# Kernel optimization log

Hardware: AMD Instinct MI355X
Metric: run time of the kernel (lower is better)

Reference implementation:

```python
import math
import jax, jax.numpy as jnp
from jax import lax
import numpy as np

D_MODEL = 1024
BATCH = 32
SEQ = 256
DEPTH = 2
DEC_BATCH = 8
DEC_SEQ = 1024
PAST_LEN = 256

GRID_W = 64
ROPE_BASE = 10000.0
Q_BLOCK = 128
EPS = 1e-6
H_A = 6
DN_A = 64
DR_A = 32
DV_A = 64
Q_RANK = 384
KV_RANK = 256
H_B = 4
DH_B = 32
DV_B = 64
H_C = 4
DK_C = 48
DV_C = 96
GATE_RANK = 16
GATE_NORM = 16.0
CHUNK = 64
WIDTH_A = H_A * DV_A
WIDTH_B = H_B * DV_B
WIDTH_C = H_C * DV_C
MIX_WIDTH = WIDTH_A + WIDTH_B + WIDTH_C
D_FF = 2816
N_MOD = 9
PROJ_SPLITS = (Q_RANK, KV_RANK, DR_A, H_B * 2 * DH_B, H_B * 2 * DH_B, H_B * DV_B,
               H_C * DK_C, H_C * DK_C, H_C * DV_C, WIDTH_C, GATE_RANK, GATE_RANK)
PROJ_COLS = sum(PROJ_SPLITS)


def rmsnorm(x, g):
    xf = x.astype(jnp.float32)
    y = xf * lax.rsqrt(jnp.mean(xf * xf, axis=-1, keepdims=True) + EPS)
    return (y * g.astype(jnp.float32)).astype(x.dtype)


def modulate_norm(x, g, shift, scale):
    return rmsnorm(x, g) * (1 + scale) + shift


def swiglu(u, w13, w2):
    a, b = jnp.split(u @ w13, 2, axis=-1)
    return (jax.nn.silu(a) * b) @ w2


def grid_positions(n):
    n_rows = n // GRID_W
    rows = jnp.repeat(jnp.arange(n_rows), GRID_W)
    cols = jnp.arange(n_rows * GRID_W) % GRID_W
    return rows, cols


def rope_1d(x, pos):
    d = x.shape[-1]
    inv = ROPE_BASE ** (-jnp.arange(0, d, 2, dtype=jnp.float32) / d)
    ang = pos.astype(jnp.float32)[:, None] * inv
    shape = (ang.shape[0],) + (1,) * (x.ndim - 3) + (d // 2,)
    cos = jnp.cos(ang).reshape(shape).astype(x.dtype)
    sin = jnp.sin(ang).reshape(shape).astype(x.dtype)
    x1, x2 = x[..., : d // 2], x[..., d // 2:]
    return jnp.concatenate([x1 * cos - x2 * sin, x1 * sin + x2 * cos], axis=-1)


def axial_rope(x):
    rows, cols = grid_positions(x.shape[1])
    h = x.shape[-1] // 2
    return jnp.concatenate([rope_1d(x[..., :h], rows), rope_1d(x[..., h:], cols)], axis=-1)


def query_blocks(fn, qs):
    b, nq = qs[0].shape[:2]
    nb = nq // Q_BLOCK
    qb = tuple(a.reshape((b, nb, Q_BLOCK) + a.shape[2:]).swapaxes(0, 1) for a in qs)
    out = lax.map(lambda t: fn(*t), qb)
    return out.swapaxes(0, 1).reshape((b, nq) + out.shape[3:])


def mla_attend(q_nope, q_rope, ckv, krope, lp):
    k_nope = jnp.einsum("bkr,rhd->bkhd", ckv, lp["mla_w_uk"].reshape(KV_RANK, H_A, DN_A))
    v = jnp.einsum("bkr,rhd->bkhd", ckv, lp["mla_w_uv"].reshape(KV_RANK, H_A, DV_A))
    scale = (DN_A + DR_A) ** -0.5

    def blk(qn, qr):
        s = jnp.einsum("bqhd,bkhd->bhqk", qn, k_nope) + jnp.einsum("bqhd,bkd->bhqk", qr, krope)
        p = jax.nn.softmax(s.astype(jnp.float32) * scale, axis=-1).astype(v.dtype)
        return jnp.einsum("bhqk,bkhd->bqhd", p, v)

    return query_blocks(blk, (q_nope, q_rope))


def diff_attend(q, k, v, lp, lam_init):
    lam = (jnp.exp(jnp.sum(lp["diff_lq1"].astype(jnp.float32) * lp["diff_lk1"].astype(jnp.float32)))
           - jnp.exp(jnp.sum(lp["diff_lq2"].astype(jnp.float32) * lp["diff_lk2"].astype(jnp.float32)))
           + lam_init)
    scale = DH_B ** -0.5

    def blk(qb):
        s = jnp.einsum("bqhjd,bkhjd->bhjqk", qb, k).astype(jnp.float32) * scale
        p = jax.nn.softmax(s, axis=-1)
        a = p[:, :, 0] - lam * p[:, :, 1]
        return jnp.einsum("bhqk,bkhd->bqhd", a.astype(v.dtype), v)

    return query_blocks(blk, (q,))


def gla_chunk_scan(q, k, v, g, s0):
    b_, n, h, _ = q.shape
    nc = n // CHUNK

    def chunks(a):
        return a.reshape(b_, nc, CHUNK, h, a.shape[-1]).transpose(1, 0, 3, 2, 4).astype(jnp.float32)

    qc, kc, vc, gc = chunks(q), chunks(k), chunks(v), chunks(g)
    bcum = jnp.cumsum(gc, axis=-2)
    blast = bcum[..., -1:, :]
    qe = qc * jnp.exp(bcum)
    ke = kc * jnp.exp(-bcum)
    kd = kc * jnp.exp(blast - bcum)
    mask = jnp.tril(jnp.ones((CHUNK, CHUNK), jnp.float32))
    attn = jnp.einsum("nbhtd,nbhsd->nbhts", qe, ke) * mask
    intra = jnp.einsum("nbhts,nbhsv->nbhtv", attn, vc)
    upd = jnp.einsum("nbhsd,nbhsv->nbhdv", kd, vc)
    decay = jnp.exp(blast[..., 0, :])

    def step(s, inp):
        dec, u = inp
        return dec[..., None] * s + u, s

    s_fin, s_in = lax.scan(step, s0.astype(jnp.float32), (decay, upd))
    o = intra + jnp.einsum("nbhtd,nbhdv->nbhtv", qe, s_in)
    o = o.transpose(1, 0, 3, 2, 4).reshape(b_, n, h, v.shape[-1])
    return o.astype(v.dtype), s_fin.astype(q.dtype)


def gla_bidir(q, k, v, g_f, g_b, s_f0, s_b0):
    o_f, s_f = gla_chunk_scan(q, k, v, g_f, s_f0)
    flip = lambda a: a[:, ::-1]
    o_b, s_b = gla_chunk_scan(flip(q), flip(k), flip(v), flip(g_b), s_b0)
    return o_f + flip(o_b), s_f, s_b


def project(u, lp):
    b_, n, _ = u.shape
    offs = np.cumsum(PROJ_SPLITS)[:-1].tolist()
    (cq, ckv, krope, qb, kb, vb, qc, kc, vc, rc, glf, glb) = jnp.split(u @ lp["w_in"], offs, axis=-1)
    q_a = (rmsnorm(cq, lp["mla_q_norm"]) @ lp["mla_w_uq"]).reshape(b_, n, H_A, DN_A + DR_A)
    g_f = jax.nn.log_sigmoid((glf @ lp["gla_wg_f"] + lp["gla_bg_f"]).astype(jnp.float32)) / GATE_NORM
    g_b = jax.nn.log_sigmoid((glb @ lp["gla_wg_b"] + lp["gla_bg_b"]).astype(jnp.float32)) / GATE_NORM
    return {
        "q_nope": q_a[..., :DN_A], "q_rope": q_a[..., DN_A:],
        "ckv": rmsnorm(ckv, lp["mla_kv_norm"]), "krope": krope,
        "q_b": qb.reshape(b_, n, H_B, 2, DH_B), "k_b": kb.reshape(b_, n, H_B, 2, DH_B),
        "v_b": vb.reshape(b_, n, H_B, DV_B),
        "q_c": qc.reshape(b_, n, H_C, DK_C) * (DK_C ** -0.5), "k_c": kc.reshape(b_, n, H_C, DK_C),
        "v_c": vc.reshape(b_, n, H_C, DV_C), "r_c": rc,
        "g_f": g_f.reshape(b_, n, H_C, DK_C), "g_b": g_b.reshape(b_, n, H_C, DK_C),
    }


def merge_groups(o_a, o_b, o_c, r_c, lp, lam_init):
    b_, n = o_a.shape[:2]
    o_a = rmsnorm(o_a.reshape(b_, n, WIDTH_A), lp["mla_out_norm"])
    o_b = (rmsnorm(o_b, lp["diff_norm"]) * (1.0 - lam_init)).reshape(b_, n, WIDTH_B)
    o_c = rmsnorm(o_c, lp["gla_norm"]).reshape(b_, n, WIDTH_C) * jax.nn.silu(r_c)
    return jnp.concatenate([o_a, o_b, o_c], axis=-1) @ lp["w_out"]


def context_mixer(u, lp, lam_init):
    p = project(u, lp)
    b_, n = u.shape[:2]
    o_a = mla_attend(p["q_nope"], p["q_rope"], p["ckv"], p["krope"], lp)
    o_b = diff_attend(p["q_b"], p["k_b"], p["v_b"], lp, lam_init)
    zeros = jnp.zeros((b_, H_C, DK_C, DV_C), u.dtype)
    o_c, s_f, s_b = gla_bidir(p["q_c"], p["k_c"], p["v_c"], p["g_f"], p["g_b"], zeros, zeros)
    out = merge_groups(o_a, o_b, o_c, p["r_c"], lp, lam_init)
    ctx = (p["ckv"], p["krope"], p["k_b"].reshape(b_, n, H_B, 2 * DH_B), p["v_b"], s_f, s_b)
    return out, ctx


def latent_mixer(u, lp, lam_init, ctx):
    ckv_c, krope_c, kb_c, vb_c, sf_c, sb_c = ctx
    p = project(u, lp)
    q_rope = axial_rope(p["q_rope"])
    krope = axial_rope(p["krope"][:, :, None, :])[:, :, 0]
    o_a = mla_attend(p["q_nope"], q_rope, jnp.concatenate([ckv_c, p["ckv"]], axis=1),
                     jnp.concatenate([krope_c, krope], axis=1), lp)
    k_all = jnp.concatenate([kb_c.reshape(kb_c.shape[:3] + (2, DH_B)), axial_rope(p["k_b"])], axis=1)
    v_all = jnp.concatenate([vb_c, p["v_b"]], axis=1)
    o_b = diff_attend(axial_rope(p["q_b"]), k_all, v_all, lp, lam_init)
    o_c, _, _ = gla_bidir(p["q_c"], p["k_c"], p["v_c"], p["g_f"], p["g_b"], sf_c, sb_c)
    return merge_groups(o_a, o_b, o_c, p["r_c"], lp, lam_init), None


def trunk_layer(x, mod, lp, mixer_fn):
    sh1, sc1, g1, sh2, sc2, g2, sh3, sc3, g3 = jnp.split(mod, N_MOD, axis=-1)
    x = x + 0.5 * g1 * swiglu(modulate_norm(x, lp["norm_ffn1"], sh1, sc1), lp["ffn1_w13"], lp["ffn1_w2"])
    mixed, aux = mixer_fn(modulate_norm(x, lp["norm_mix"], sh2, sc2))
    x = x + g2 * mixed
    x = x + 0.5 * g3 * swiglu(modulate_norm(x, lp["norm_ffn2"], sh3, sc3), lp["ffn2_w13"], lp["ffn2_w2"])
    return x, aux


def setup_inputs(seed: int = 0) -> dict:
    key = jax.random.key(seed)
    ks = iter(jax.random.split(key, 48))

    def nrm(shape, scale):
        return jax.random.normal(next(ks), shape, jnp.float32) * scale

    def gain(shape):
        return 1.0 + nrm(shape, 0.05)

    L, D = DEPTH, D_MODEL
    return {
        "x_prompt": nrm((BATCH, SEQ, D), 1.0),
        "x_sample": nrm((DEC_BATCH, DEC_SEQ, D), 1.0),
        "cache_mla_ckv": nrm((DEC_BATCH, L, PAST_LEN, KV_RANK), 1.0),
        "cache_mla_krope": nrm((DEC_BATCH, L, PAST_LEN, DR_A), 1.0),
        "cache_diff_k": nrm((DEC_BATCH, L, PAST_LEN, H_B, 2 * DH_B), 1.0),
        "cache_diff_v": nrm((DEC_BATCH, L, PAST_LEN, H_B, DV_B), 1.0),
        "state_gla_fwd": nrm((DEC_BATCH, L, H_C, DK_C, DV_C), 0.5),
        "state_gla_bwd": nrm((DEC_BATCH, L, H_C, DK_C, DV_C), 0.5),
        "c": nrm((DEC_BATCH, D), 1.0),
        "c_ctx": nrm((D,), 1.0),
        "w_mod": nrm((L, D, N_MOD * D), 0.5 * D ** -0.5),
        "b_mod": nrm((L, N_MOD * D), 0.02),
        "norm_ffn1": gain((L, D)),
        "ffn1_w13": nrm((L, D, 2 * D_FF), D ** -0.5),
        "ffn1_w2": nrm((L, D_FF, D), D_FF ** -0.5),
        "norm_mix": gain((L, D)),
        "w_in": nrm((L, D, PROJ_COLS), D ** -0.5),
        "mla_q_norm": gain((L, Q_RANK)),
        "mla_w_uq": nrm((L, Q_RANK, H_A * (DN_A + DR_A)), Q_RANK ** -0.5),
        "mla_kv_norm": gain((L, KV_RANK)),
        "mla_w_uk": nrm((L, KV_RANK, H_A * DN_A), KV_RANK ** -0.5),
        "mla_w_uv": nrm((L, KV_RANK, H_A * DV_A), KV_RANK ** -0.5),
        "mla_out_norm": gain((L, WIDTH_A)),
        "diff_lq1": nrm((L, DH_B), 0.1),
        "diff_lk1": nrm((L, DH_B), 0.1),
        "diff_lq2": nrm((L, DH_B), 0.1),
# ... rest of the reference not shown
```

## Files before the change

kernel.hip:

```cpp
#include <hip/hip_runtime.h>
#include <hip/hip_cooperative_groups.h>
#include <cstdio>
#include <cstdint>
namespace cg = cooperative_groups;
#ifndef PROBE_MIXER2
#define PROBE_MIXER2 0
#endif
#ifndef PROBE_SYNC2
#define PROBE_SYNC2 0
#endif
namespace pg8 {
#define PG8_LAS __attribute__((address_space(3)))
typedef unsigned short bf16_t;
typedef short bf16x8 __attribute__((ext_vector_type(8)));
typedef float f32x4 __attribute__((ext_vector_type(4)));
typedef unsigned u32x4 __attribute__((ext_vector_type(4)));
constexpr int BM = 256, BK = 64, HALF = 128, HTB = HALF * BK * 2  , STAGE_BYTES = 8 * HTB, NXCD = 8, WGM = 8;

__host__ __device__ __forceinline__ int lds_byte(int r, int c) { const int st = (r >> 4) * 2 + (c >> 5), rr = r & 15, cc = c & 31, ob = rr * 64 + cc * 2; return st * 1024 + (ob ^ (((ob >> 9) & 1) << 5)); }
__host__ __device__ __forceinline__ void stage_rc(int b, int& R, int& C) { const int st = b / 1024, sb = b % 1024, swz = sb ^ (((sb >> 9) & 1) << 5); R = (st >> 1) * 16 + swz / 64; C = (st & 1) * 32 + (swz % 64) / 2; }
__host__ __device__ __forceinline__ int perm32(int rho) { const int n = rho >> 4, i = rho & 15; return 8 * (i >> 2) + 4 * n + (i & 3); }

struct Unit { int pm, pn; };
struct Gemm { const bf16_t* A; const bf16_t* Bt; int M, N, K; };

struct StaticOrder {
    int nM, nN, nwg, G, c;
    __host__ __device__ void init(int M, int N, int G_, int c_) { nM = M / BM; nN = N / BM; nwg = nM * nN; G = G_; c = c_; }
    __host__ __device__ bool next(int i, Unit& u) const {
        const long L = (long)i * G + c; if (L >= nwg) return false;
        int wgid = (int)L; { const int q = nwg / NXCD, r = nwg % NXCD, xcd = wgid % NXCD, off = wgid / NXCD; wgid = (xcd < r ? xcd * (q + 1) : r * (q + 1) + (xcd - r) * q) + off; }
        const int nig = WGM * nN, gid = wgid / nig, fm = gid * WGM, gsz = (nM - fm) < WGM ? (nM - fm) : WGM;
        u.pm = fm + ((wgid % nig) % gsz); u.pn = (wgid % nig) / gsz; return true;
    }
    __device__ __forceinline__ void a_ready(const Unit&) const {}
    __device__ __forceinline__ void done(const Unit&) const {}
};

__device__ __forceinline__ unsigned cvt_pk_bf16(float lo, float hi) { unsigned r; asm volatile("v_cvt_pk_bf16_f32 %0, %1, %2" : "=v"(r) : "v"(lo), "v"(hi)); return r; }
struct EpiSwiglu {
    static constexpr bool PERM = true, AFTER_DRAIN = false;
    bf16_t* O; int ldc;
    __device__ __forceinline__ void operator()(const f32x4 (&acc)[2][2][4][2], const Unit& u, int wr, int wc, int fr, int fq) const {
        const int row0 = u.pm * BM + wr * 64 + fr; const int col0 = u.pn * HALF + wc * 32 + 8 * fq;
#pragma unroll
        for (int ai = 0; ai < 2; ++ai)
#pragma unroll
            for (int m = 0; m < 4; ++m) {
                bf16_t* rowp = O + (size_t)(row0 + ai * HALF + m * 16) * ldc + col0;
                float r[8];
#pragma unroll
                for (int n = 0; n < 2; ++n)
#pragma unroll
                    for (int e = 0; e < 4; ++e) { const float a = acc[ai][0][m][n][e], b = acc[ai][1][m][n][e];
                        const float s = a * __builtin_amdgcn_rcpf(1.0f + __builtin_amdgcn_exp2f(-1.4426950408889634f * a)); r[n * 4 + e] = s * b; }
                u32x4 w; w.x = cvt_pk_bf16(r[0], r[1]); w.y = cvt_pk_bf16(r[2], r[3]); w.z = cvt_pk_bf16(r[4], r[5]); w.w = cvt_pk_bf16(r[6], r[7]);
                *(u32x4*)rowp = w;
            }
    }
};
struct EpiResid {
    static constexpr bool PERM = false, AFTER_DRAIN = false;
// ... 395 lines not shown
    l_ = l_ * alpha + ps; m_ = mn;
#pragma unroll
    for (int dt = 0; dt < 4; ++dt) O[dt] = O[dt] * alpha;
#pragma unroll
    for (int kb = 0; kb < 2; ++kb) {
        v4u pw; pw.x = pk2(s[2 * kb][0], s[2 * kb][1]); pw.y = pk2(s[2 * kb][2], s[2 * kb][3]); pw.z = pk2(s[2 * kb + 1][0], s[2 * kb + 1][1]); pw.w = pk2(s[2 * kb + 1][2], s[2 * kb + 1][3]);
        const bf16x8 pf = __builtin_bit_cast(bf16x8, pw);
#pragma unroll
        for (int dt = 0; dt < 4; ++dt) {
            LAS const unsigned char* vp = Vt + (32 * kb + 4 * g + (r >> 2)) * vstr + (16 * dt + 4 * (r & 3)) * 2;
            const s16x4 lo = vtr(vp), hi = vtr(vp + 16 * vstr);
            const bf16x8 vf = {lo[0], lo[1], lo[2], lo[3], hi[0], hi[1], hi[2], hi[3]};
            O[dt] = mfma16(vf, pf, O[dt]);
        }
    }
}

constexpr int KSTR_A = 208, VSTR = 144, KSTR_B = 144;
constexpr int ATT_K_OFF = 0, ATT_V_OFF = 16384;

__device__ __forceinline__ void mla_unit(Frame& F, int l, bool lat, int b, int h, int qt) {
    unsigned char* ws = F.ws; const bf16* QA = (const bf16*)(ws + WS_QA); const bf16* KNV = (const bf16*)(ws + WS_KNV); const bf16* KR = (const bf16*)(ws + WS_KR); bf16* MIX = (bf16*)(ws + WS_U);
    const int tok0 = lat ? MCTX + b * 1024 + qt * 128 : b * 256 + qt * 128, keyrow0 = lat ? MCTX + b * 1280 : b * 256, NK = lat ? 1280 : 256;
    const int lane = F.lane, r = lane & 15, g = lane >> 4; const int trow = tok0 + 16 * F.wave + r;
    bf16x8 qf[3];
#pragma unroll
    for (int ks = 0; ks < 3; ++ks) qf[ks] = *(const bf16x8*)(QA + (size_t)trow * 768 + h * 96 + 32 * ks + 8 * g);
    if (lat) {
        const float* R = (const float*)(ws + WS_ROPE); const int t = qt * 128 + 16 * F.wave + r; const int pos = g < 2 ? (t >> 6) : (t & 63);
        const v4u me = __builtin_bit_cast(v4u, qf[2]); v4u pa; float o[8];
#pragma unroll
        for (int d = 0; d < 4; ++d) pa[d] = (unsigned)__shfl_xor((int)me[d], 16);
#pragma unroll
        for (int i = 0; i < 8; ++i) { const float x = (i & 1) ? bfhi(me[i >> 1]) : bflo(me[i >> 1]), xp = (i & 1) ? bfhi(pa[i >> 1]) : bflo(pa[i >> 1]);
            const float c = R[(pos * 8 + i) * 2], s = R[(pos * 8 + i) * 2 + 1]; o[i] = (g & 1) ? (xp * s + x * c) : (x * c - xp * s); }
        v4u w; w.x = pk2(o[0], o[1]); w.y = pk2(o[2], o[3]); w.z = pk2(o[4], o[5]); w.w = pk2(o[6], o[7]); qf[2] = __builtin_bit_cast(bf16x8, w);
    }
    float m_ = -1e30f, l_ = 0.f; f32x4 O[4];
#pragma unroll
    for (int dt = 0; dt < 4; ++dt) O[dt] = (f32x4){0.f, 0.f, 0.f, 0.f};
    LAS unsigned char* Kt = F.lds + ATT_K_OFF; LAS unsigned char* Vt = F.lds + ATT_V_OFF;
    const float sl2 = 0.10206207261596575f * 1.4426950408889634f;
    for (int k0 = 0; k0 < NK; k0 += 64) {
        __syncthreads();
        for (int c = F.tid; c < 1280; c += NTHR) {
            if (c < 512) { const int row = c >> 3, ch = c & 7; *(LAS v4u*)(Kt + row * KSTR_A + ch * 16) = *(const v4u*)(KNV + (size_t)(keyrow0 + k0 + row) * 768 + h * 64 + ch * 8); }
            else if (c < 768) { const int cc = c - 512, row = cc >> 2, ch = cc & 3; *(LAS v4u*)(Kt + row * KSTR_A + 128 + ch * 16) = *(const v4u*)(KR + (size_t)(keyrow0 + k0 + row) * 32 + ch * 8); }
            else { const int cc = c - 768, row = cc >> 3, ch = cc & 7; *(LAS v4u*)(Vt + row * VSTR + ch * 16) = *(const v4u*)(KNV + (size_t)(keyrow0 + k0 + row) * 768 + 384 + h * 64 + ch * 8); }
        }
        __syncthreads();
        attn_tile<3>(qf, Kt, KSTR_A, Vt, VSTR, sl2, m_, l_, O, lane);
    }
    const float il = 1.0f / l_;
#pragma unroll
    for (int dt = 0; dt < 4; ++dt) { v2u o; o.x = pk2(O[dt][0] * il, O[dt][1] * il); o.y = pk2(O[dt][2] * il, O[dt][3] * il);
        *(v2u*)(MIX + (size_t)trow * 1024 + h * 64 + 16 * dt + 4 * g) = o; }
}

__device__ __forceinline__ void diff_unit(Frame& F, int l, bool lat, int b, int h, int qt) {
    unsigned char* ws = F.ws; const bf16* QB = (const bf16*)(ws + WS_QB); const bf16* KB = (const bf16*)(ws + WS_KB); const bf16* VB = (const bf16*)(ws + WS_VB); bf16* MIX = (bf16*)(ws + WS_U);
    const int tok0 = lat ? MCTX + b * 1024 + qt * 128 : b * 256 + qt * 128, keyrow0 = lat ? MCTX + b * 1280 : b * 256, NK = lat ? 1280 : 256;
    const int lane = F.lane, r = lane & 15, g = lane >> 4; const int trow = tok0 + 16 * F.wave + r;
    bf16x8 q0[1], q1[1];
    q0[0] = *(const bf16x8*)(QB + (size_t)trow * 256 + h * 64 + 8 * g); q1[0] = *(const bf16x8*)(QB + (size_t)trow * 256 + h * 64 + 32 + 8 * g);
    float m0 = -1e30f, l0 = 0.f, m1 = -1e30f, l1 = 0.f; f32x4 O0[4], O1[4];
#pragma unroll
    for (int dt = 0; dt < 4; ++dt) { O0[dt] = (f32x4){0.f, 0.f, 0.f, 0.f}; O1[dt] = (f32x4){0.f, 0.f, 0.f, 0.f}; }
    LAS unsigned char* Kt = F.lds + ATT_K_OFF; LAS unsigned char* Vt = F.lds + ATT_V_OFF;
    const float sl2 = 0.17677669529663687f * 1.4426950408889634f;
    for (int k0 = 0; k0 < NK; k0 += 64) {
        __syncthreads();
        for (int c = F.tid; c < 1024; c += NTHR) {
            if (c < 512) { const int row = c >> 3, ch = c & 7; *(LAS v4u*)(Kt + row * KSTR_B + ch * 16) = *(const v4u*)(KB + (size_t)(keyrow0 + k0 + row) * 256 + h * 64 + ch * 8); }
            else { const int cc = c - 512, row = cc >> 3, ch = cc & 7; *(LAS v4u*)(Vt + row * VSTR + ch * 16) = *(const v4u*)(VB + (size_t)(keyrow0 + k0 + row) * 256 + h * 64 + ch * 8); }
        }
        __syncthreads();
        attn_tile<1>(q0, Kt, KSTR_B, Vt, VSTR, sl2, m0, l0, O0, lane);
        attn_tile<1>(q1, Kt + 64, KSTR_B, Vt, VSTR, sl2, m1, l1, O1, lane);
    }
    float d1 = 0.f, d2 = 0.f;
    #pragma unroll 4
    for (int i = 0; i < 32; ++i) { d1 += F.in[I_LQ1][l * 32 + i] * F.in[I_LK1][l * 32 + i]; d2 += F.in[I_LQ2][l * 32 + i] * F.in[I_LK2][l * 32 + i]; }
    const float lam = expf(d1) - expf(d2) + (l == 0 ? 0.2f : (0.8f - 0.6f * 0.7408182206817179f));
    const float i0 = 1.0f / l0, i1 = lam / l1;
#pragma unroll
    for (int dt = 0; dt < 4; ++dt) { v2u o; o.x = pk2(O0[dt][0] * i0 - O1[dt][0] * i1, O0[dt][1] * i0 - O1[dt][1] * i1); o.y = pk2(O0[dt][2] * i0 - O1[dt][2] * i1, O0[dt][3] * i0 - O1[dt][3] * i1);
        *(v2u*)(MIX + (size_t)trow * 1024 + 384 + h * 64 + 16 * dt + 4 * g) = o; }
}

constexpr int GL_GS = 0, GL_QE = 12288, GL_KE = 21504, GL_KDT = 30720, GL_VT = 37632, GL_ST = 51456, GL_AT = 65280, GL_STR = 144;
__device__ __forceinline__ void gla_unit(Frame& F, int l, bool lat, int b, int h, int dir) {
    unsigned char* ws = F.ws; const bf16* P = (const bf16*)(ws + WS_PH); bf16* MIX = (bf16*)(ws + WS_U); bf16* OCB = (bf16*)(ws + WS_OCB);
    const int N = lat ? 1024 : 256, nc = N / 64, tokbase = lat ? MCTX + b * 1024 : b * 256;
    const int lane = F.lane, r = lane & 15, g = lane >> 4, w = F.wave, tid = F.tid;
    LAS float* GS = (LAS float*)(F.lds + GL_GS);
    LAS unsigned char* QE = F.lds + GL_QE; LAS unsigned char* KE = F.lds + GL_KE; LAS unsigned char* KDT = F.lds + GL_KDT; LAS unsigned char* VT = F.lds + GL_VT; LAS unsigned char* ST = F.lds + GL_ST; LAS unsigned char* AT = F.lds + GL_AT;
    const float* wg = F.in[dir ? I_WGB : I_WGF] + l * 16 * 192; const float* bg = F.in[dir ? I_BGB : I_BGF] + l * 192;
    __syncthreads();
    for (int i = tid; i < (64 + 64 + 96) * 12; i += NTHR) { const int row = i / 12, c = i % 12; LAS unsigned char* base = row < 64 ? QE + row * GL_STR : (row < 128 ? KE + (row - 64) * GL_STR : ST + (row - 128) * GL_STR);
        *(LAS unsigned*)(base + 96 + c * 4) = 0u; }
    f32x4 S[3];
#pragma unroll
    for (int dt = 0; dt < 3; ++dt) S[dt] = (f32x4){0.f, 0.f, 0.f, 0.f};
    if (lat && w < 6) { const float* s0 = F.in[dir ? I_SB : I_SF] + (size_t)((b * 2 + l) * 4 + h) * 4608;
#pragma unroll
        for (int dt = 0; dt < 3; ++dt)
#pragma unroll
            for (int j = 0; j < 4; ++j) S[dt][j] = s0[(16 * dt + 4 * g + j) * 96 + 16 * w + r]; }
    if (w < 6) {
#pragma unroll
        for (int dt = 0; dt < 3; ++dt) { v2u o; o.x = pk2(S[dt][0], S[dt][1]); o.y = pk2(S[dt][2], S[dt][3]); *(LAS v2u*)(ST + (16 * w + r) * GL_STR + (16 * dt + 4 * g) * 2) = o; }
    }
    for (int c = 0; c < nc; ++c) {
        __syncthreads();
        for (int i = tid; i < 3072; i += NTHR) { const int s = i / 48, d = i % 48; const int pi = 64 * c + s; const int tok = tokbase + (dir ? N - 1 - pi : pi);
            const bf16* gl = P + (size_t)tok * PCOLS + PC_GLF + dir * 16; float x = bg[h * 48 + d];
#pragma unroll
            for (int q = 0; q < 16; ++q) x += bf2f(gl[q]) * wg[q * 192 + h * 48 + d];
            const float ls = fminf(x, 0.f) - log1pf(__expf(-fabsf(x)));
            GS[s * 48 + d] = ls * (1.0f / 16.0f); }
        __syncthreads();
        if (tid < 48) { float a = 0.f; for (int s = 0; s < 64; ++s) { a += GS[s * 48 + tid]; GS[s * 48 + tid] = a; } }
        __syncthreads();
        for (int i = tid; i < 3072; i += NTHR) { const int s = i / 48, d = i % 48; const int pi = 64 * c + s; const int tok = tokbase + (dir ? N - 1 - pi : pi);
            const float bc = GS[s * 48 + d], bl = GS[63 * 48 + d];
            const float qv = bf2f(P[(size_t)tok * PCOLS + PC_GQ + h * 48 + d]) * 0.14433756729740643f, kv = bf2f(P[(size_t)tok * PCOLS + PC_GK + h * 48 + d]);
            *(LAS bf16*)(QE + s * GL_STR + d * 2) = f2bf(qv * __expf(bc)); *(LAS bf16*)(KE + s * GL_STR + d * 2) = f2bf(kv * __expf(-bc)); *(LAS bf16*)(KDT + d * GL_STR + s * 2) = f2bf(kv * __expf(bl - bc)); }
        for (int i = tid; i < 6144; i += NTHR) { const int s = i / 96, v = i % 96; const int pi = 64 * c + s; const int tok = tokbase + (dir ? N - 1 - pi : pi);
            *(LAS bf16*)(VT + v * GL_STR + s * 2) = P[(size_t)tok * PCOLS + PC_GV + h * 96 + v]; }
        __syncthreads();
#pragma unroll
        for (int tl = 0; tl < 2; ++tl) { const int tile = 2 * w + tl, ti = tile >> 2, si = tile & 3; f32x4 cc = (f32x4){0.f, 0.f, 0.f, 0.f};
#pragma unroll
            for (int ks = 0; ks < 2; ++ks) { const bf16x8 a = *(LAS const bf16x8*)(KE + (16 * si + r) * GL_STR + (32 * ks + 8 * g) * 2); const bf16x8 bq = *(LAS const bf16x8*)(QE + (16 * ti + r) * GL_STR + (32 * ks + 8 * g) * 2); cc = mfma16(a, bq, cc); }
            const int tq = 16 * ti + r; float o[4];
#pragma unroll
            for (int j = 0; j < 4; ++j) o[j] = (16 * si + 4 * g + j <= tq) ? cc[j] : 0.f;
            v2u ow; ow.x = pk2(o[0], o[1]); ow.y = pk2(o[2], o[3]); *(LAS v2u*)(AT + tq * GL_STR + (16 * si + 4 * g) * 2) = ow; }
        if (w < 6) {
#pragma unroll
            for (int dt = 0; dt < 3; ++dt) { f32x4 u = (f32x4){0.f, 0.f, 0.f, 0.f};
#pragma unroll
                for (int ks = 0; ks < 2; ++ks) { const bf16x8 a = *(LAS const bf16x8*)(KDT + (16 * dt + r) * GL_STR + (32 * ks + 8 * g) * 2); const bf16x8 bv = *(LAS const bf16x8*)(VT + (16 * w + r) * GL_STR + (32 * ks + 8 * g) * 2); u = mfma16(a, bv, u); }
#pragma unroll
                for (int j = 0; j < 4; ++j) S[dt][j] = __expf(GS[63 * 48 + 16 * dt + 4 * g + j]) * S[dt][j] + u[j]; }
        }
        __syncthreads();
#pragma unroll
        for (int tl = 0; tl < 3; ++tl) { const int tile = w + 8 * tl, ti = tile / 6, vi = tile % 6; f32x4 cc = (f32x4){0.f, 0.f, 0.f, 0.f};
#pragma unroll
            for (int ks = 0; ks < 2; ++ks) { const bf16x8 a = *(LAS const bf16x8*)(VT + (16 * vi + r) * GL_STR + (32 * ks + 8 * g) * 2); const bf16x8 bq = *(LAS const bf16x8*)(AT + (16 * ti + r) * GL_STR + (32 * ks + 8 * g) * 2); cc = mfma16(a, bq, cc); }
#pragma unroll
            for (int ks = 0; ks < 2; ++ks) { const bf16x8 a = *(LAS const bf16x8*)(ST + (16 * vi + r) * GL_STR + (32 * ks + 8 * g) * 2); const bf16x8 bq = *(LAS const bf16x8*)(QE + (16 * ti + r) * GL_STR + (32 * ks + 8 * g) * 2); cc = mfma16(a, bq, cc); }
            const int pi = 64 * c + 16 * ti + r; const int tok = tokbase + (dir ? N - 1 - pi : pi);
            v2u ow; ow.x = pk2(cc[0], cc[1]); ow.y = pk2(cc[2], cc[3]);
            bf16* dst = dir ? OCB + (size_t)tok * 384 + h * 96 + 16 * vi + 4 * g : MIX + (size_t)tok * 1024 + 640 + h * 96 + 16 * vi + 4 * g;
            *(v2u*)dst = ow; }
        __syncthreads();
        if (w < 6) {
#pragma unroll
            for (int dt = 0; dt < 3; ++dt) { v2u o; o.x = pk2(S[dt][0], S[dt][1]); o.y = pk2(S[dt][2], S[dt][3]); *(LAS v2u*)(ST + (16 * w + r) * GL_STR + (16 * dt + 4 * g) * 2) = o; }
        }
    }
    if (!lat && w < 6) { float* so = F.out + (dir ? O_SB : O_SF) + (size_t)((b * 2 + l) * 4 + h) * 4608;
#pragma unroll
        for (int dt = 0; dt < 3; ++dt)
#pragma unroll
            for (int j = 0; j < 4; ++j) so[(16 * dt + 4 * g + j) * 96 + 16 * w + r] = S[dt][j]; }
}

constexpr int NU_GL = 64, NU_ML = 384, NU_DL = 256, NU_GC = 256, NU_MC = 384, NU_DC = 256, NU_ALL = NU_GL + NU_ML + NU_DL + NU_GC + NU_MC + NU_DC;
__device__ __forceinline__ void mixer_phase(Frame& F, int l, int rep) {
    LAS int* us = (LAS int*)(F.lds + 140000);
    unsigned* ctr = (unsigned*)(F.ws + WS_CTL) + 64 * l + 256 * rep;
    for (;;) {
        __syncthreads();
        if (F.tid == 0) *us = (int)atomicAdd(ctr, 1u);
        __syncthreads();
        int u = *us; if (u >= NU_ALL) break;
        int type, lat, b, h, x;
        if (u < NU_GL) { type = 0; lat = 1; b = u >> 3; h = (u >> 1) & 3; x = u & 1; }
        else if ((u -= NU_GL) < NU_ML) { type = 1; lat = 1; b = u / 48; const int rr = u % 48; h = rr >> 3; x = rr & 7; }
        else if ((u -= NU_ML) < NU_DL) { type = 2; lat = 1; b = u >> 5; const int rr = u & 31; h = rr >> 3; x = rr & 7; }
        else if ((u -= NU_DL) < NU_GC) { type = 0; lat = 0; b = u >> 3; h = (u >> 1) & 3; x = u & 1; }
        else if ((u -= NU_GC) < NU_MC) { type = 1; lat = 0; b = u / 12; const int rr = u % 12; h = rr >> 1; x = rr & 1; }
        else { u -= NU_MC; type = 2; lat = 0; b = u >> 3; const int rr = u & 7; h = rr >> 1; x = rr & 1; }
// ... 121 lines not shown
    F.in = kin; F.out = (float*)kin[N_IN]; F.ws = (unsigned char*)kin[N_IN + 1];
    unsigned char* ws = F.ws;
    float* X = F.out + O_X;
    volatile LAS unsigned* bst = (volatile LAS unsigned*)(F.lds + 140032);
    if (F.tid < 2) bst[F.tid] = 0u;
    __syncthreads();
    XcdBarrier xbar = xcd_barrier_post((unsigned*)(ws + WS_CTL + 65536), bst);
    bf16* U = (bf16*)(ws + WS_U); bf16* PH = (bf16*)(ws + WS_PH);
    const float* MOD = (const float*)(ws + WS_MOD);
    const int bx = (int)blockIdx.x;

#pragma unroll 1
    for (int st = 0; st < 28; ++st) {
        const int l = st / 14, k = st % 14;
        { int t = threadIdx.x; asm volatile("" : "+v"(t)); F.tid = t; F.lane = t & 63; F.wave = __builtin_amdgcn_readfirstlane(t >> 6); F.gw = blockIdx.x * NWAVES + F.wave;
          asm volatile("" : "+s"(kin)); F.in = kin; F.out = (float*)kin[N_IN]; X = F.out + O_X;
          unsigned char* w2 = (unsigned char*)kin[N_IN + 1]; asm volatile("" : "+s"(w2)); F.ws = w2; ws = w2; U = (bf16*)(ws + WS_U); PH = (bf16*)(ws + WS_PH); MOD = (const float*)(ws + WS_MOD); }
        const float* modl = MOD + (size_t)l * 9 * 9216;
        const bool first = (l == 0 && k <= 3);
        const float* xc = first ? F.in[I_XP] : X; const float* xl = first ? F.in[I_XS] : X + (size_t)MCTX * D;
        if (k == 0) { prep_phase(F, l); }
        else if (k == 1 || k == 4 || k == 11) { const int ni = k == 1 ? 0 : (k == 4 ? 1 : 2);
            norm_phase(F, xc, xl, F.in[k == 1 ? I_NF1 : (k == 4 ? I_NMIX : I_NF2)] + l * D, modl, ni, U); }
        else if (k == 2 || k == 12) { pg8::Gemm g{U, (const bf16*)(ws + (k == 2 ? WS_WT13A : WS_WT13B)), MTOK, 2 * DFF, D}; pg8::StaticOrder S; S.init(MTOK, 2 * DFF, F.G, bx); pg8::EpiSwiglu E{PH, DFF};
            pg8::gemm_phase<pg8::EpiSwiglu, pg8::StaticOrder, true, true>(F.lds, g, S, E); }
        else if (k == 3 || k == 10 || k == 13) {
            const bf16* A = k == 10 ? U : PH; const bf16* Bt = (const bf16*)(ws + (k == 3 ? WS_WT2A : (k == 10 ? WS_WTOUT : WS_WT2B))); const int K = k == 10 ? D : DFF;
            const int gi = k == 3 ? 2 : (k == 10 ? 5 : 8); const float gs = k == 10 ? 1.0f : 0.5f;
            pg8::Gemm g{A, Bt, MTOK, D, K}; pg8::StaticOrder S; S.init(MTOK, D, F.G, bx); pg8::EpiResid E{xc, xl, X, modl + gi * 1024, gs};
            pg8::gemm_phase<pg8::EpiResid, pg8::StaticOrder, true, true>(F.lds, g, S, E); }
        else if (k == 5 || k == 7) {
            const int nj = k == 7 ? 2 : 1;
#pragma unroll 1
            for (int j = 0; j < nj; ++j) {
                const bf16* A = k == 5 ? U : (const bf16*)(ws + (j == 0 ? WS_CQN : WS_CKV)); const bf16* Bt = (const bf16*)(ws + (k == 5 ? WS_WTIN : (j == 0 ? WS_WTUQ : WS_WTUKV)));
                bf16* O = k == 5 ? PH : (bf16*)(ws + (j == 0 ? WS_QA : WS_KNV));
                const int M = (k == 7 && j == 1) ? NKEYROWS : MTOK, N = k == 5 ? PCOLS : 768, K = k == 5 ? D : (j == 0 ? 384 : 256);
                pg8::Gemm g{A, Bt, M, N, K}; pg8::StaticOrder S; S.init(M, N, F.G, (bx + 64 * j) % F.G); pg8::EpiBf16P E{O, N};
                pg8::gemm_phase<pg8::EpiBf16P, pg8::StaticOrder, true, true>(F.lds, g, S, E); } }
        else if (k == 6) postproj_phase(F, l);
        else if (k == 8) { mixer_phase(F, l, 0);
#if PROBE_MIXER2
            xcd_barrier(xbar); mixer_phase(F, l, 1);
#endif
        }
        else merge_phase(F, l);
        if (st == 0) grid.sync(); else xcd_barrier(xbar);
    }
    final_norm_phase(F, X, F.in[I_FNORM]);
}

extern "C" void kernel_launch(void* const* d_in, const int* in_sizes, int n_in, void* d_out, int out_size, void* d_ws, size_t ws_size, hipStream_t stream) {
    static int grid = 0;
    if (grid == 0) {
        if (n_in != N_IN || ws_size < WS_END) { fprintf(stderr, "kernel_launch: unexpected n_in %d or ws_size %zu\n", n_in, ws_size); grid = -1; return; }
        int dev = 0, cus = 0, per_cu = 0;
        (void)hipGetDevice(&dev); (void)hipDeviceGetAttribute(&cus, hipDeviceAttributeMultiprocessorCount, dev);
        if (hipFuncSetAttribute((const void*)mega_fwd, hipFuncAttributeMaxDynamicSharedMemorySize, LDS_BYTES) != hipSuccess) fprintf(stderr, "kernel_launch: hipFuncSetAttribute failed\n");
        if (hipOccupancyMaxActiveBlocksPerMultiprocessor(&per_cu, (const void*)mega_fwd, NTHR, LDS_BYTES) != hipSuccess || per_cu < 1) { fprintf(stderr, "kernel_launch: occupancy query gave %d\n", per_cu); per_cu = 1; }
        (void)hipGetLastError();
        grid = cus * per_cu;
    }
    if (grid < 0) return;
    (void)hipMemsetAsync((char*)d_ws + WS_CTL, 0, 131072, stream);
    Args a{};
    for (int i = 0; i < N_IN; ++i) a.in[i] = (const float*)d_in[i];
    a.out = (float*)d_out; a.ws = (unsigned char*)d_ws;
    void* kargs[] = {&a};
    hipError_t e = hipLaunchCooperativeKernel((const void*)mega_fwd, dim3(grid), dim3(NTHR), kargs, LDS_BYTES, stream);
    if (e != hipSuccess) fprintf(stderr, "kernel_launch: cooperative launch failed: %s (grid %d)\n", hipGetErrorString(e), grid);
// ... 2 lines not shown
```

Measured before the change: 2.557 ms.

## Prefetch attention KV tiles into registers and restructure GLA chunk staging

MLA and DiffAttn units now hold each thread's next K/V tile in registers, loading it from global memory while the current tile is processed, so the staging loop loses its per-element index math and its load latency. The GLA unit stages raw q/k/v/gate rows into LDS with register prefetch of the next chunk, and caches the gate weights in registers. It replaces the single-thread serial cumsum with a two-level parallel prefix scan, reads V through transposed LDS loads instead of a separate transposed copy, and skips MFMAs for fully masked tiles. The bf16 pack uses a builtin conversion instead of inline asm, and probe macros (off by default) are added. The new scheme raises register pressure and LDS layout complexity.

```diff
diff --git a/kernel.hip b/kernel.hip
--- a/kernel.hip
+++ b/kernel.hip
@@ -9,6 +9,12 @@
 #ifndef PROBE_SYNC2
 #define PROBE_SYNC2 0
 #endif
+#ifndef PROBE_G13
+#define PROBE_G13 0
+#endif
+#ifndef PROBE_BAR2
+#define PROBE_BAR2 0
+#endif
 namespace pg8 {
 #define PG8_LAS __attribute__((address_space(3)))
 typedef unsigned short bf16_t;
@@ -37,7 +43,8 @@
     __device__ __forceinline__ void done(const Unit&) const {}
 };
 
-__device__ __forceinline__ unsigned cvt_pk_bf16(float lo, float hi) { unsigned r; asm volatile("v_cvt_pk_bf16_f32 %0, %1, %2" : "=v"(r) : "v"(lo), "v"(hi)); return r; }
+typedef float f32x2_cv __attribute__((ext_vector_type(2))); typedef __bf16 bf16x2_cv __attribute__((ext_vector_type(2)));
+__device__ __forceinline__ unsigned cvt_pk_bf16(float lo, float hi) { f32x2_cv v = {lo, hi}; bf16x2_cv b = __builtin_convertvector(v, bf16x2_cv); return __builtin_bit_cast(unsigned, b); }
 struct EpiSwiglu {
     static constexpr bool PERM = true, AFTER_DRAIN = false;
     bf16_t* O; int ldc;
@@ -479,7 +486,14 @@
 __device__ __forceinline__ void mla_unit(Frame& F, int l, bool lat, int b, int h, int qt) {
     unsigned char* ws = F.ws; const bf16* QA = (const bf16*)(ws + WS_QA); const bf16* KNV = (const bf16*)(ws + WS_KNV); const bf16* KR = (const bf16*)(ws + WS_KR); bf16* MIX = (bf16*)(ws + WS_U);
     const int tok0 = lat ? MCTX + b * 1024 + qt * 128 : b * 256 + qt * 128, keyrow0 = lat ? MCTX + b * 1280 : b * 256, NK = lat ? 1280 : 256;
-    const int lane = F.lane, r = lane & 15, g = lane >> 4; const int trow = tok0 + 16 * F.wave + r;
+    const int lane = F.lane, r = lane & 15, g = lane >> 4, tid = F.tid; const int trow = tok0 + 16 * F.wave + r;
+    LAS unsigned char* Kt = F.lds + ATT_K_OFF; LAS unsigned char* Vt = F.lds + ATT_V_OFF;
+    const bf16* s0 = KNV + (size_t)(keyrow0 + (tid >> 3)) * 768 + h * 64 + (tid & 7) * 8; LAS unsigned char* d0 = Kt + (tid >> 3) * KSTR_A + (tid & 7) * 16;
+    const bf16* s1; LAS unsigned char* d1; size_t st1;
+    if (tid < 256) { s1 = KR + (size_t)(keyrow0 + (tid >> 2)) * 32 + (tid & 3) * 8; d1 = Kt + (tid >> 2) * KSTR_A + 128 + (tid & 3) * 16; st1 = 64 * 32; }
+    else { const int cc = tid - 256; s1 = KNV + (size_t)(keyrow0 + (cc >> 3)) * 768 + 384 + h * 64 + (cc & 7) * 8; d1 = Vt + (cc >> 3) * VSTR + (cc & 7) * 16; st1 = 64 * 768; }
+    const int c2 = (tid & 255) + 256; const bf16* s2 = KNV + (size_t)(keyrow0 + (c2 >> 3)) * 768 + 384 + h * 64 + (c2 & 7) * 8; LAS unsigned char* d2 = Vt + (c2 >> 3) * VSTR + (c2 & 7) * 16;
+    v4u p0 = *(const v4u*)s0, p1 = *(const v4u*)s1, p2 = *(const v4u*)s2;
     bf16x8 qf[3];
 #pragma unroll
     for (int ks = 0; ks < 3; ++ks) qf[ks] = *(const bf16x8*)(QA + (size_t)trow * 768 + h * 96 + 32 * ks + 8 * g);
@@ -496,16 +510,12 @@
     float m_ = -1e30f, l_ = 0.f; f32x4 O[4];
 #pragma unroll
     for (int dt = 0; dt < 4; ++dt) O[dt] = (f32x4){0.f, 0.f, 0.f, 0.f};
-    LAS unsigned char* Kt = F.lds + ATT_K_OFF; LAS unsigned char* Vt = F.lds + ATT_V_OFF;
     const float sl2 = 0.10206207261596575f * 1.4426950408889634f;
     for (int k0 = 0; k0 < NK; k0 += 64) {
         __syncthreads();
-        for (int c = F.tid; c < 1280; c += NTHR) {
-            if (c < 512) { const int row = c >> 3, ch = c & 7; *(LAS v4u*)(Kt + row * KSTR_A + ch * 16) = *(const v4u*)(KNV + (size_t)(keyrow0 + k0 + row) * 768 + h * 64 + ch * 8); }
-            else if (c < 768) { const int cc = c - 512, row = cc >> 2, ch = cc & 3; *(LAS v4u*)(Kt + row * KSTR_A + 128 + ch * 16) = *(const v4u*)(KR + (size_t)(keyrow0 + k0 + row) * 32 + ch * 8); }
-            else { const int cc = c - 768, row = cc >> 3, ch = cc & 7; *(LAS v4u*)(Vt + row * VSTR + ch * 16) = *(const v4u*)(KNV + (size_t)(keyrow0 + k0 + row) * 768 + 384 + h * 64 + ch * 8); }
-        }
-        __syncthreads();
+        *(LAS v4u*)d0 = p0; *(LAS v4u*)d1 = p1; if (tid < 256) *(LAS v4u*)d2 = p2;
+        __syncthreads();
+        if (k0 + 64 < NK) { s0 += 64 * 768; s1 += st1; s2 += 64 * 768; p0 = *(const v4u*)s0; p1 = *(const v4u*)s1; p2 = *(const v4u*)s2; }
         attn_tile<3>(qf, Kt, KSTR_A, Vt, VSTR, sl2, m_, l_, O, lane);
     }
     const float il = 1.0f / l_;
@@ -517,42 +527,61 @@
 __device__ __forceinline__ void diff_unit(Frame& F, int l, bool lat, int b, int h, int qt) {
     unsigned char* ws = F.ws; const bf16* QB = (const bf16*)(ws + WS_QB); const bf16* KB = (const bf16*)(ws + WS_KB); const bf16* VB = (const bf16*)(ws + WS_VB); bf16* MIX = (bf16*)(ws + WS_U);
     const int tok0 = lat ? MCTX + b * 1024 + qt * 128 : b * 256 + qt * 128, keyrow0 = lat ? MCTX + b * 1280 : b * 256, NK = lat ? 1280 : 256;
-    const int lane = F.lane, r = lane & 15, g = lane >> 4; const int trow = tok0 + 16 * F.wave + r;
+    const int lane = F.lane, r = lane & 15, g = lane >> 4, tid = F.tid; const int trow = tok0 + 16 * F.wave + r;
+    LAS unsigned char* Kt = F.lds + ATT_K_OFF; LAS unsigned char* Vt = F.lds + ATT_V_OFF;
+    const bf16* s0 = KB + (size_t)(keyrow0 + (tid >> 3)) * 256 + h * 64 + (tid & 7) * 8; LAS unsigned char* d0 = Kt + (tid >> 3) * KSTR_B + (tid & 7) * 16;
+    const bf16* s1 = VB + (size_t)(keyrow0 + (tid >> 3)) * 256 + h * 64 + (tid & 7) * 8; LAS unsigned char* d1 = Vt + (tid >> 3) * VSTR + (tid & 7) * 16;
+    v4u p0 = *(const v4u*)s0, p1 = *(const v4u*)s1;
     bf16x8 q0[1], q1[1];
     q0[0] = *(const bf16x8*)(QB + (size_t)trow * 256 + h * 64 + 8 * g); q1[0] = *(const bf16x8*)(QB + (size_t)trow * 256 + h * 64 + 32 + 8 * g);
     float m0 = -1e30f, l0 = 0.f, m1 = -1e30f, l1 = 0.f; f32x4 O0[4], O1[4];
 #pragma unroll
     for (int dt = 0; dt < 4; ++dt) { O0[dt] = (f32x4){0.f, 0.f, 0.f, 0.f}; O1[dt] = (f32x4){0.f, 0.f, 0.f, 0.f}; }
-    LAS unsigned char* Kt = F.lds + ATT_K_OFF; LAS unsigned char* Vt = F.lds + ATT_V_OFF;
     const float sl2 = 0.17677669529663687f * 1.4426950408889634f;
     for (int k0 = 0; k0 < NK; k0 += 64) {
         __syncthreads();
-        for (int c = F.tid; c < 1024; c += NTHR) {
-            if (c < 512) { const int row = c >> 3, ch = c & 7; *(LAS v4u*)(Kt + row * KSTR_B + ch * 16) = *(const v4u*)(KB + (size_t)(keyrow0 + k0 + row) * 256 + h * 64 + ch * 8); }
-            else { const int cc = c - 512, row = cc >> 3, ch = cc & 7; *(LAS v4u*)(Vt + row * VSTR + ch * 16) = *(const v4u*)(VB + (size_t)(keyrow0 + k0 + row) * 256 + h * 64 + ch * 8); }
-        }
-        __syncthreads();
+        *(LAS v4u*)d0 = p0; *(LAS v4u*)d1 = p1;
+        __syncthreads();
+        if (k0 + 64 < NK) { s0 += 64 * 256; s1 += 64 * 256; p0 = *(const v4u*)s0; p1 = *(const v4u*)s1; }
         attn_tile<1>(q0, Kt, KSTR_B, Vt, VSTR, sl2, m0, l0, O0, lane);
         attn_tile<1>(q1, Kt + 64, KSTR_B, Vt, VSTR, sl2, m1, l1, O1, lane);
     }
-    float d1 = 0.f, d2 = 0.f;
-    #pragma unroll 4
-    for (int i = 0; i < 32; ++i) { d1 += F.in[I_LQ1][l * 32 + i] * F.in[I_LK1][l * 32 + i]; d2 += F.in[I_LQ2][l * 32 + i] * F.in[I_LK2][l * 32 + i]; }
-    const float lam = expf(d1) - expf(d2) + (l == 0 ? 0.2f : (0.8f - 0.6f * 0.7408182206817179f));
+    float d1_ = 0.f, d2_ = 0.f;
+#pragma unroll 4
+    for (int i = 0; i < 32; ++i) { d1_ += F.in[I_LQ1][l * 32 + i] * F.in[I_LK1][l * 32 + i]; d2_ += F.in[I_LQ2][l * 32 + i] * F.in[I_LK2][l * 32 + i]; }
+    const float lam = expf(d1_) - expf(d2_) + (l == 0 ? 0.2f : (0.8f - 0.6f * 0.7408182206817179f));
     const float i0 = 1.0f / l0, i1 = lam / l1;
 #pragma unroll
     for (int dt = 0; dt < 4; ++dt) { v2u o; o.x = pk2(O0[dt][0] * i0 - O1[dt][0] * i1, O0[dt][1] * i0 - O1[dt][1] * i1); o.y = pk2(O0[dt][2] * i0 - O1[dt][2] * i1, O0[dt][3] * i0 - O1[dt][3] * i1);
         *(v2u*)(MIX + (size_t)trow * 1024 + 384 + h * 64 + 16 * dt + 4 * g) = o; }
 }
 
-constexpr int GL_GS = 0, GL_QE = 12288, GL_KE = 21504, GL_KDT = 30720, GL_VT = 37632, GL_ST = 51456, GL_AT = 65280, GL_STR = 144;
+constexpr int GL_RQ = 0, GL_RK = 6144, GL_RV = 12288, GL_RG = 25600, GL_T = 27648, GL_BL = 29184, GL_QE = 29440, GL_KE = 38656, GL_KDT = 47872, GL_ST = 54784, GL_AT = 68608, GL_STR = 144, GL_VSTR = 208;
 __device__ __forceinline__ void gla_unit(Frame& F, int l, bool lat, int b, int h, int dir) {
     unsigned char* ws = F.ws; const bf16* P = (const bf16*)(ws + WS_PH); bf16* MIX = (bf16*)(ws + WS_U); bf16* OCB = (bf16*)(ws + WS_OCB);
     const int N = lat ? 1024 : 256, nc = N / 64, tokbase = lat ? MCTX + b * 1024 : b * 256;
     const int lane = F.lane, r = lane & 15, g = lane >> 4, w = F.wave, tid = F.tid;
-    LAS float* GS = (LAS float*)(F.lds + GL_GS);
-    LAS unsigned char* QE = F.lds + GL_QE; LAS unsigned char* KE = F.lds + GL_KE; LAS unsigned char* KDT = F.lds + GL_KDT; LAS unsigned char* VT = F.lds + GL_VT; LAS unsigned char* ST = F.lds + GL_ST; LAS unsigned char* AT = F.lds + GL_AT;
-    const float* wg = F.in[dir ? I_WGB : I_WGF] + l * 16 * 192; const float* bg = F.in[dir ? I_BGB : I_BGF] + l * 192;
+    LAS unsigned char* L = F.lds;
+    LAS float* T = (LAS float*)(L + GL_T); LAS float* BL = (LAS float*)(L + GL_BL);
+    LAS unsigned char* QE = L + GL_QE; LAS unsigned char* KE = L + GL_KE; LAS unsigned char* KDT = L + GL_KDT; LAS unsigned char* ST = L + GL_ST; LAS unsigned char* AT = L + GL_AT; LAS unsigned char* RV = L + GL_RV;
+    int soff[4]; int doff[4]; int srow[4];
+#pragma unroll
+    for (int i = 0; i < 4; ++i) { const int id = (tid + 512 * i) % 1664; const int s = id / 26, j = id % 26; srow[i] = s;
+        if (j < 6) { soff[i] = PC_GQ + h * 48 + 8 * j; doff[i] = GL_RQ + s * 96 + 16 * j; }
+        else if (j < 12) { soff[i] = PC_GK + h * 48 + 8 * (j - 6); doff[i] = GL_RK + s * 96 + 16 * (j - 6); }
+        else if (j < 24) { soff[i] = PC_GV + h * 96 + 8 * (j - 12); doff[i] = GL_RV + s * GL_VSTR + 16 * (j - 12); }
+        else { soff[i] = PC_GLF + dir * 16 + 8 * (j - 24); doff[i] = GL_RG + s * 32 + 16 * (j - 24); } }
+    v4u pre[4];
+#define GLA_LOAD(c) do { _Pragma("unroll") for (int i = 0; i < 4; ++i) { const int pi = 64 * (c) + srow[i]; const int tok = tokbase + (dir ? N - 1 - pi : pi); pre[i] = *(const v4u*)(P + (size_t)tok * PCOLS + soff[i]); } } while (0)
+    GLA_LOAD(0);
+    const int d = tid % 48, sg = tid / 48;
+    float wgr[16]; float bgd = 0.f;
+    if (tid < 384) { const float* wg = F.in[dir ? I_WGB : I_WGF] + l * 16 * 192 + h * 48 + d; bgd = F.in[dir ? I_BGB : I_BGF][l * 192 + h * 48 + d];
+#pragma unroll
+        for (int q = 0; q < 16; ++q) wgr[q] = wg[q * 192]; }
+    else {
+#pragma unroll
+        for (int q = 0; q < 16; ++q) wgr[q] = 0.f; }
     __syncthreads();
     for (int i = tid; i < (64 + 64 + 96) * 12; i += NTHR) { const int row = i / 12, c = i % 12; LAS unsigned char* base = row < 64 ? QE + row * GL_STR : (row < 128 ? KE + (row - 64) * GL_STR : ST + (row - 128) * GL_STR);
         *(LAS unsigned*)(base + 96 + c * 4) = 0u; }
@@ -564,61 +593,80 @@
         for (int dt = 0; dt < 3; ++dt)
 #pragma unroll
             for (int j = 0; j < 4; ++j) S[dt][j] = s0[(16 * dt + 4 * g + j) * 96 + 16 * w + r]; }
-    if (w < 6) {
-#pragma unroll
-        for (int dt = 0; dt < 3; ++dt) { v2u o; o.x = pk2(S[dt][0], S[dt][1]); o.y = pk2(S[dt][2], S[dt][3]); *(LAS v2u*)(ST + (16 * w + r) * GL_STR + (16 * dt + 4 * g) * 2) = o; }
-    }
     for (int c = 0; c < nc; ++c) {
         __syncthreads();
-        for (int i = tid; i < 3072; i += NTHR) { const int s = i / 48, d = i % 48; const int pi = 64 * c + s; const int tok = tokbase + (dir ? N - 1 - pi : pi);
-            const bf16* gl = P + (size_t)tok * PCOLS + PC_GLF + dir * 16; float x = bg[h * 48 + d];
-#pragma unroll
-            for (int q = 0; q < 16; ++q) x += bf2f(gl[q]) * wg[q * 192 + h * 48 + d];
-            const float ls = fminf(x, 0.f) - log1pf(__expf(-fabsf(x)));
-            GS[s * 48 + d] = ls * (1.0f / 16.0f); }
-        __syncthreads();
-        if (tid < 48) { float a = 0.f; for (int s = 0; s < 64; ++s) { a += GS[s * 48 + tid]; GS[s * 48 + tid] = a; } }
-        __syncthreads();
-        for (int i = tid; i < 3072; i += NTHR) { const int s = i / 48, d = i % 48; const int pi = 64 * c + s; const int tok = tokbase + (dir ? N - 1 - pi : pi);
-            const float bc = GS[s * 48 + d], bl = GS[63 * 48 + d];
-            const float qv = bf2f(P[(size_t)tok * PCOLS + PC_GQ + h * 48 + d]) * 0.14433756729740643f, kv = bf2f(P[(size_t)tok * PCOLS + PC_GK + h * 48 + d]);
-            *(LAS bf16*)(QE + s * GL_STR + d * 2) = f2bf(qv * __expf(bc)); *(LAS bf16*)(KE + s * GL_STR + d * 2) = f2bf(kv * __expf(-bc)); *(LAS bf16*)(KDT + d * GL_STR + s * 2) = f2bf(kv * __expf(bl - bc)); }
-        for (int i = tid; i < 6144; i += NTHR) { const int s = i / 96, v = i % 96; const int pi = 64 * c + s; const int tok = tokbase + (dir ? N - 1 - pi : pi);
-            *(LAS bf16*)(VT + v * GL_STR + s * 2) = P[(size_t)tok * PCOLS + PC_GV + h * 96 + v]; }
+        if (w < 6) {
+#pragma unroll
+            for (int dt = 0; dt < 3; ++dt) { v2u o; o.x = pk2(S[dt][0], S[dt][1]); o.y = pk2(S[dt][2], S[dt][3]); *(LAS v2u*)(ST + (16 * w + r) * GL_STR + (16 * dt + 4 * g) * 2) = o; }
+        }
+#pragma unroll
+        for (int i = 0; i < 4; ++i) if (i < 3 || tid < 128) *(LAS v4u*)(L + doff[i]) = pre[i];
+        __syncthreads();
+        if (c + 1 < nc) GLA_LOAD(c + 1);
+        float pfx[8];
+        if (tid < 384) {
+#pragma unroll
+            for (int i = 0; i < 8; ++i) { const LAS unsigned* gp = (const LAS unsigned*)(L + GL_RG + (8 * sg + i) * 32); float x = bgd;
+#pragma unroll
+                for (int q = 0; q < 8; ++q) { const unsigned wv = gp[q]; x += bflo(wv) * wgr[2 * q] + bfhi(wv) * wgr[2 * q + 1]; }
+                const float ls = (fminf(x, 0.f) - log1pf(__expf(-fabsf(x)))) * (1.0f / 16.0f);
+                pfx[i] = i == 0 ? ls : pfx[i - 1] + ls; }
+            T[sg * 48 + d] = pfx[7];
+        }
+        __syncthreads();
+        if (tid < 384) {
+            float off = 0.f, tot = 0.f;
+#pragma unroll
+            for (int q = 0; q < 8; ++q) { const float t = T[q * 48 + d]; tot += t; off += q < sg ? t : 0.f; }
+            if (sg == 0) BL[d] = tot;
+            unsigned kd[4]; float kdv[8];
+#pragma unroll
+            for (int i = 0; i < 8; ++i) { const int s = 8 * sg + i; const float bc = pfx[i] + off;
+                const float qv = bf2f(*(const LAS bf16*)(L + GL_RQ + s * 96 + d * 2)) * 0.14433756729740643f, kv = bf2f(*(const LAS bf16*)(L + GL_RK + s * 96 + d * 2));
+                *(LAS bf16*)(QE + s * GL_STR + d * 2) = f2bf(qv * __expf(bc)); *(LAS bf16*)(KE + s * GL_STR + d * 2) = f2bf(kv * __expf(-bc)); kdv[i] = kv * __expf(tot - bc); }
+#pragma unroll
+            for (int i = 0; i < 4; ++i) kd[i] = pk2(kdv[2 * i], kdv[2 * i + 1]);
+            *(LAS v4u*)(KDT + d * GL_STR + sg * 16) = (v4u){kd[0], kd[1], kd[2], kd[3]};
+        }
         __syncthreads();
 #pragma unroll
         for (int tl = 0; tl < 2; ++tl) { const int tile = 2 * w + tl, ti = tile >> 2, si = tile & 3; f32x4 cc = (f32x4){0.f, 0.f, 0.f, 0.f};
-#pragma unroll
-            for (int ks = 0; ks < 2; ++ks) { const bf16x8 a = *(LAS const bf16x8*)(KE + (16 * si + r) * GL_STR + (32 * ks + 8 * g) * 2); const bf16x8 bq = *(LAS const bf16x8*)(QE + (16 * ti + r) * GL_STR + (32 * ks + 8 * g) * 2); cc = mfma16(a, bq, cc); }
+            if (si <= ti) {
+#pragma unroll
+                for (int ks = 0; ks < 2; ++ks) { const bf16x8 a = *(LAS const bf16x8*)(KE + (16 * si + r) * GL_STR + (32 * ks + 8 * g) * 2); const bf16x8 bq = *(LAS const bf16x8*)(QE + (16 * ti + r) * GL_STR + (32 * ks + 8 * g) * 2); cc = mfma16(a, bq, cc); }
+            }
             const int tq = 16 * ti + r; float o[4];
 #pragma unroll
             for (int j = 0; j < 4; ++j) o[j] = (16 * si + 4 * g + j <= tq) ? cc[j] : 0.f;
             v2u ow; ow.x = pk2(o[0], o[1]); ow.y = pk2(o[2], o[3]); *(LAS v2u*)(AT + tq * GL_STR + (16 * si + 4 * g) * 2) = ow; }
         if (w < 6) {
+            bf16x8 bv[2];
+#pragma unroll
+            for (int ks = 0; ks < 2; ++ks) { LAS const unsigned char* vp = RV + (32 * ks + 8 * g + (r >> 2)) * GL_VSTR + (16 * w + 4 * (r & 3)) * 2; const s16x4 lo = vtr(vp), hi = vtr(vp + 4 * GL_VSTR);
+                bv[ks] = (bf16x8){lo[0], lo[1], lo[2], lo[3], hi[0], hi[1], hi[2], hi[3]}; }
 #pragma unroll
             for (int dt = 0; dt < 3; ++dt) { f32x4 u = (f32x4){0.f, 0.f, 0.f, 0.f};
 #pragma unroll
-                for (int ks = 0; ks < 2; ++ks) { const bf16x8 a = *(LAS const bf16x8*)(KDT + (16 * dt + r) * GL_STR + (32 * ks + 8 * g) * 2); const bf16x8 bv = *(LAS const bf16x8*)(VT + (16 * w + r) * GL_STR + (32 * ks + 8 * g) * 2); u = mfma16(a, bv, u); }
-#pragma unroll
-                for (int j = 0; j < 4; ++j) S[dt][j] = __expf(GS[63 * 48 + 16 * dt + 4 * g + j]) * S[dt][j] + u[j]; }
+                for (int ks = 0; ks < 2; ++ks) { const bf16x8 a = *(LAS const bf16x8*)(KDT + (16 * dt + r) * GL_STR + (32 * ks + 8 * g) * 2); u = mfma16(a, bv[ks], u); }
+#pragma unroll
+                for (int j = 0; j < 4; ++j) S[dt][j] = __expf(BL[16 * dt + 4 * g + j]) * S[dt][j] + u[j]; }
+        } else {
         }
         __syncthreads();
 #pragma unroll
         for (int tl = 0; tl < 3; ++tl) { const int tile = w + 8 * tl, ti = tile / 6, vi = tile % 6; f32x4 cc = (f32x4){0.f, 0.f, 0.f, 0.f};
 #pragma unroll
-            for (int ks = 0; ks < 2; ++ks) { const bf16x8 a = *(LAS const bf16x8*)(VT + (16 * vi + r) * GL_STR + (32 * ks + 8 * g) * 2); const bf16x8 bq = *(LAS const bf16x8*)(AT + (16 * ti + r) * GL_STR + (32 * ks + 8 * g) * 2); cc = mfma16(a, bq, cc); }
+            for (int ks = 0; ks < 2; ++ks) { LAS const unsigned char* vp = RV + (32 * ks + 8 * g + (r >> 2)) * GL_VSTR + (16 * vi + 4 * (r & 3)) * 2; const s16x4 lo = vtr(vp), hi = vtr(vp + 4 * GL_VSTR);
+                const bf16x8 a = {lo[0], lo[1], lo[2], lo[3], hi[0], hi[1], hi[2], hi[3]};
+                const bf16x8 bq = *(LAS const bf16x8*)(AT + (16 * ti + r) * GL_STR + (32 * ks + 8 * g) * 2); cc = mfma16(a, bq, cc); }
 #pragma unroll
             for (int ks = 0; ks < 2; ++ks) { const bf16x8 a = *(LAS const bf16x8*)(ST + (16 * vi + r) * GL_STR + (32 * ks + 8 * g) * 2); const bf16x8 bq = *(LAS const bf16x8*)(QE + (16 * ti + r) * GL_STR + (32 * ks + 8 * g) * 2); cc = mfma16(a, bq, cc); }
             const int pi = 64 * c + 16 * ti + r; const int tok = tokbase + (dir ? N - 1 - pi : pi);
             v2u ow; ow.x = pk2(cc[0], cc[1]); ow.y = pk2(cc[2], cc[3]);
             bf16* dst = dir ? OCB + (size_t)tok * 384 + h * 96 + 16 * vi + 4 * g : MIX + (size_t)tok * 1024 + 640 + h * 96 + 16 * vi + 4 * g;
             *(v2u*)dst = ow; }
-        __syncthreads();
-        if (w < 6) {
-#pragma unroll
-            for (int dt = 0; dt < 3; ++dt) { v2u o; o.x = pk2(S[dt][0], S[dt][1]); o.y = pk2(S[dt][2], S[dt][3]); *(LAS v2u*)(ST + (16 * w + r) * GL_STR + (16 * dt + 4 * g) * 2) = o; }
-        }
-    }
+    }
+#undef GLA_LOAD
     if (!lat && w < 6) { float* so = F.out + (dir ? O_SB : O_SF) + (size_t)((b * 2 + l) * 4 + h) * 4608;
 #pragma unroll
         for (int dt = 0; dt < 3; ++dt)
@@ -786,8 +834,15 @@
         if (k == 0) { prep_phase(F, l); }
         else if (k == 1 || k == 4 || k == 11) { const int ni = k == 1 ? 0 : (k == 4 ? 1 : 2);
             norm_phase(F, xc, xl, F.in[k == 1 ? I_NF1 : (k == 4 ? I_NMIX : I_NF2)] + l * D, modl, ni, U); }
-        else if (k == 2 || k == 12) { pg8::Gemm g{U, (const bf16*)(ws + (k == 2 ? WS_WT13A : WS_WT13B)), MTOK, 2 * DFF, D}; pg8::StaticOrder S; S.init(MTOK, 2 * DFF, F.G, bx); pg8::EpiSwiglu E{PH, DFF};
-            pg8::gemm_phase<pg8::EpiSwiglu, pg8::StaticOrder, true, true>(F.lds, g, S, E); }
+        else if (k == 2 || k == 12) {
+#if PROBE_G13
+#pragma unroll 1
+          for (int rep = 0; rep < 2; ++rep) {
+#else
+          {
+#endif
+            pg8::Gemm g{U, (const bf16*)(ws + (k == 2 ? WS_WT13A : WS_WT13B)), MTOK, 2 * DFF, D}; pg8::StaticOrder S; S.init(MTOK, 2 * DFF, F.G, bx); pg8::EpiSwiglu E{PH, DFF};
+            pg8::gemm_phase<pg8::EpiSwiglu, pg8::StaticOrder, true, true>(F.lds, g, S, E); } }
         else if (k == 3 || k == 10 || k == 13) {
             const bf16* A = k == 10 ? U : PH; const bf16* Bt = (const bf16*)(ws + (k == 3 ? WS_WT2A : (k == 10 ? WS_WTOUT : WS_WT2B))); const int K = k == 10 ? D : DFF;
             const int gi = k == 3 ? 2 : (k == 10 ? 5 : 8); const float gs = k == 10 ? 1.0f : 0.5f;
@@ -810,6 +865,9 @@
         }
         else merge_phase(F, l);
         if (st == 0) grid.sync(); else xcd_barrier(xbar);
+#if PROBE_BAR2
+        if (k == 8) xcd_barrier(xbar);
+#endif
     }
     final_norm_phase(F, X, F.in[I_FNORM]);
 }
```

Measured after the change: 2.301 ms. -10.0%, faster.
